# Performance work log

Measured on AMD Instinct MI355X. Metric: run time of the kernel, lower is better.

The kernel has to match this reference:

```python
"""Hybrid bidirectional encoder trunk (DEPTH layers) with parallel head groups.

Each layer: h = RMSNorm_pre(x); one combined input projection of h is partitioned into
  [pool input u | pool gate zp | q | k | v | attention gate za];
  head group A: multi-scale centred pooling mixer (4 channel groups, windows 2/4/8/16,
    cumulative-sum means minus the token, per-group linear map, per-channel scale), gated by silu(zp);
  head group B: bidirectional differential attention (4 heads, two softmax maps per head,
    rotary positions, learned lambda, per-head RMSNorm, (1 - lambda_init) scaling), gated by silu(za);
  the two group outputs are concatenated and mapped by one output projection;
  x = x + RMSNorm_post(out).
The same parameter arrays process two request groups:
  x_prompt (BATCH, SEQ, D_MODEL) -> y_prompt (BATCH, SEQ, D_MODEL)
  x_sample (DEC_BATCH, DEC_SEQ, D_MODEL) -> y_sample (DEC_BATCH, DEC_SEQ, D_MODEL)
"""
import math
import jax, jax.numpy as jnp
from jax import lax

D_MODEL = 1024
BATCH = 2
SEQ = 16384
DEPTH = 2
DEC_BATCH = 8
DEC_SEQ = 4096

MIX_WIDTH = D_MODEL
POOL_WIDTH = MIX_WIDTH // 2
ATTN_WIDTH = MIX_WIDTH - POOL_WIDTH
POOL_WINDOWS = (2, 4, 8, 16)
N_POOL_GROUPS = len(POOL_WINDOWS)
POOL_GROUP_DIM = POOL_WIDTH // N_POOL_GROUPS
DIFF_HEAD_DIM = 64
N_HEADS = ATTN_WIDTH // (2 * DIFF_HEAD_DIM)
V_HEAD_DIM = 2 * DIFF_HEAD_DIM
ROPE_THETA = 10000.0
Q_BLOCK = 128
NORM_EPS = 1e-6
SUBLN_EPS = 1e-5
IN_WIDTH = 2 * POOL_WIDTH + 4 * ATTN_WIDTH
SPLIT_POINTS = (POOL_WIDTH, 2 * POOL_WIDTH, 2 * POOL_WIDTH + ATTN_WIDTH,
                2 * POOL_WIDTH + 2 * ATTN_WIDTH, 2 * POOL_WIDTH + 3 * ATTN_WIDTH)


def rms_norm(x, g, eps=NORM_EPS):
    xf = x.astype(jnp.float32)
    y = xf * lax.rsqrt(jnp.mean(xf * xf, axis=-1, keepdims=True) + eps)
    return (y * g.astype(jnp.float32)).astype(x.dtype)


def rope(x, S):
    dh = x.shape[-1]
    pos = jnp.arange(S, dtype=jnp.float32)
    inv_freq = ROPE_THETA ** (-jnp.arange(0, dh, 2, dtype=jnp.float32) / dh)
    ang = pos[:, None] * inv_freq[None, :]
    cos = jnp.concatenate([jnp.cos(ang), jnp.cos(ang)], -1)[None, :, None, None, :].astype(x.dtype)
    sin = jnp.concatenate([jnp.sin(ang), jnp.sin(ang)], -1)[None, :, None, None, :].astype(x.dtype)
    x1, x2 = jnp.split(x, 2, axis=-1)
    return x * cos + jnp.concatenate([-x2, x1], axis=-1) * sin


def multiscale_pool(u, pool_w, pool_scale):
    B, S, _ = u.shape
    uf = u.astype(jnp.float32).reshape(B, S, N_POOL_GROUPS, POOL_GROUP_DIM)
    cs = jnp.concatenate([jnp.zeros((B, 1, N_POOL_GROUPS, POOL_GROUP_DIM), jnp.float32),
                          jnp.cumsum(uf, axis=1)], axis=1)
    t = jnp.arange(S)
    means = []
    for g, w in enumerate(POOL_WINDOWS):
        lo = jnp.clip(t - w // 2, 0, S)
        hi = jnp.clip(t - w // 2 + w, 0, S)
        csg = cs[:, :, g]
        s = jnp.take(csg, hi, axis=1) - jnp.take(csg, lo, axis=1)
        means.append(s / (hi - lo).astype(jnp.float32)[None, :, None])
    diff = (jnp.stack(means, axis=2) - uf).astype(u.dtype)
    out = jnp.einsum('bsgc,gcd->bsgd', diff, pool_w).reshape(B, S, POOL_WIDTH)
    return out * pool_scale


def diff_attention(q, k, v, lam, subln_g, lambda_init):
    B, S, H, _, dh = q.shape
    nblk = S // Q_BLOCK
    qb = q.reshape(B, nblk, Q_BLOCK, H, 2, dh).transpose(1, 0, 2, 3, 4, 5)
    scale = dh ** -0.5

    def block(qblk):
        s = jnp.einsum('bqhcd,bkhcd->bhcqk', qblk, k,
                       preferred_element_type=jnp.float32) * scale
        p = jax.nn.softmax(s, axis=-1)
        a = p[:, :, 0] - lam * p[:, :, 1]
        return jnp.einsum('bhqk,bkhe->bqhe', a.astype(v.dtype), v)

    o = lax.map(block, qb)
    o = o.transpose(1, 0, 2, 3, 4).reshape(B, S, H, V_HEAD_DIM)
    o = rms_norm(o, subln_g, SUBLN_EPS) * (1.0 - lambda_init)
    return o.reshape(B, S, ATTN_WIDTH)


def layer(x, l, pre_g, w_in, pool_w, pool_scale, lq1, lk1, lq2, lk2, subln_g, w_out, post_g):
    B, S, _ = x.shape
    h = rms_norm(x, pre_g)
    proj = h @ w_in
    u, zp, q, k, v, za = jnp.split(proj, SPLIT_POINTS, axis=-1)
    pool_out = multiscale_pool(u, pool_w, pool_scale) * jax.nn.silu(zp)
    q = rope(q.reshape(B, S, N_HEADS, 2, DIFF_HEAD_DIM), S)
    k = rope(k.reshape(B, S, N_HEADS, 2, DIFF_HEAD_DIM), S)
    v = v.reshape(B, S, N_HEADS, V_HEAD_DIM)
    lambda_init = 0.8 - 0.6 * math.exp(-0.3 * l)
    lam = (jnp.exp(jnp.sum(lq1.astype(jnp.float32) * lk1.astype(jnp.float32)))
           - jnp.exp(jnp.sum(lq2.astype(jnp.float32) * lk2.astype(jnp.float32)))
           + lambda_init)
    attn_out = diff_attention(q, k, v, lam, subln_g, lambda_init) * jax.nn.silu(za)
    y = jnp.concatenate([pool_out, attn_out], axis=-1) @ w_out
    return x + rms_norm(y, post_g)


def trunk(x, pre_norm_g, w_in, pool_w, pool_scale, lambda_q1, lambda_k1,
          lambda_q2, lambda_k2, subln_g, w_out, post_norm_g):
    for l in range(DEPTH):
        x = layer(x, l, pre_norm_g[l], w_in[l], pool_w[l], pool_scale[l],
                  lambda_q1[l], lambda_k1[l], lambda_q2[l], lambda_k2[l],
                  subln_g[l], w_out[l], post_norm_g[l])
    return x


def setup_inputs(seed: int = 0) -> dict:
    key = jax.random.key(seed)
    ks = jax.random.split(key, 14)
    f32 = jnp.float32
    return {
        "x_prompt": jax.random.normal(ks[0], (BATCH, SEQ, D_MODEL), f32),
        "x_sample": jax.random.normal(ks[1], (DEC_BATCH, DEC_SEQ, D_MODEL), f32),
        "pre_norm_g": 1.0 + 0.02 * jax.random.normal(ks[2], (DEPTH, D_MODEL), f32),
        "w_in": jax.random.normal(ks[3], (DEPTH, D_MODEL, IN_WIDTH), f32) * D_MODEL ** -0.5,
        "pool_w": jax.random.normal(ks[4], (DEPTH, N_POOL_GROUPS, POOL_GROUP_DIM, POOL_GROUP_DIM), f32) * POOL_GROUP_DIM ** -0.5,
        "pool_scale": 1.0 + 0.02 * jax.random.normal(ks[5], (DEPTH, POOL_WIDTH), f32),
        "lambda_q1": 0.1 * jax.random.normal(ks[6], (DEPTH, DIFF_HEAD_DIM), f32),
        "lambda_k1": 0.1 * jax.random.normal(ks[7], (DEPTH, DIFF_HEAD_DIM), f32),
        "lambda_q2": 0.1 * jax.random.normal(ks[8], (DEPTH, DIFF_HEAD_DIM), f32),
        "lambda_k2": 0.1 * jax.random.normal(ks[9], (DEPTH, DIFF_HEAD_DIM), f32),
        "subln_g": 1.0 + 0.02 * jax.random.normal(ks[10], (DEPTH, V_HEAD_DIM), f32),
        "w_out": jax.random.normal(ks[11], (DEPTH, MIX_WIDTH, D_MODEL), f32) * MIX_WIDTH ** -0.5,
        "post_norm_g": 1.0 + 0.02 * jax.random.normal(ks[12], (DEPTH, D_MODEL), f32),
    }


def reference(x_prompt, x_sample, pre_norm_g, w_in, pool_w, pool_scale, lambda_q1, lambda_k1,
              lambda_q2, lambda_k2, subln_g, w_out, post_norm_g):
    y_prompt = trunk(x_prompt, pre_norm_g, w_in, pool_w, pool_scale, lambda_q1, lambda_k1,
                     lambda_q2, lambda_k2, subln_g, w_out, post_norm_g)
    y_sample = trunk(x_sample, pre_norm_g, w_in, pool_w, pool_scale, lambda_q1, lambda_k1,
                     lambda_q2, lambda_k2, subln_g, w_out, post_norm_g)
    return (y_prompt, y_sample)
```

## Files before the change

### kernel.hip

```cpp
#include <hip/hip_runtime.h>
#include <hip/hip_cooperative_groups.h>
#include <cstdio>
#include <cstdint>
namespace cg = cooperative_groups;

#ifndef REP_ATT
#define REP_ATT 0
#endif
#ifndef REP_POST
#define REP_POST 0
#endif
#ifndef REP_GEMM
#define REP_GEMM 0
#endif
#ifndef MK_MULTI
#define MK_MULTI 0
#endif

typedef unsigned short bf16_t;
using bf16x8 = __attribute__((ext_vector_type(8))) short;
using s16x4  = __attribute__((ext_vector_type(4))) short;
using f32x16 = __attribute__((ext_vector_type(16))) float;
using f32x4  = __attribute__((ext_vector_type(4))) float;
using u32x4  = __attribute__((ext_vector_type(4))) unsigned;
using u32x2  = __attribute__((ext_vector_type(2))) unsigned;

#define XCD_BAR_WORDS 3456
constexpr int NT_THREADS = 512;
constexpr int T_TOK = 65536, TP = 32768, DM = 1024, NPROJ = 3072, DEPTH = 2;
constexpr int S_P = 16384, S_S = 4096;
constexpr int C_ZP = 0, C_ZA = 512, C_U = 1024, C_Q = 1536, C_K = 2048, C_V = 2560;
constexpr int LDX = 2048;
constexpr float QSCALE = 0.125f * 1.4426950408889634f;
constexpr size_t SHM_BYTES = 131072 + 4096;

struct Params {
  const float* xp; const float* xs; const float* pre_g; const float* w_in; const float* pool_w; const float* pool_scale;
  const float* lq1; const float* lk1; const float* lq2; const float* lk2; const float* subln_g; const float* w_out; const float* post_g;
  float* out; bf16_t* WinT; bf16_t* WoutT; bf16_t* proj; float* rinv; float* rope; float* lam; float* kmax2; unsigned* bar;
};

#define SBAR() __builtin_amdgcn_sched_barrier(0)
__device__ __forceinline__ unsigned cvtpk(float lo, float hi) {
  unsigned r; asm volatile("v_cvt_pk_bf16_f32 %0, %1, %2" : "=v"(r) : "v"(lo), "v"(hi)); return r;
}
__device__ __forceinline__ float bf2f(unsigned short b) { return __uint_as_float(((unsigned)b) << 16); }
__device__ __forceinline__ float bflo(unsigned w) { return __uint_as_float(w << 16); }
__device__ __forceinline__ float bfhi(unsigned w) { return __uint_as_float(w & 0xffff0000u); }
__device__ __forceinline__ bf16_t f2bf(float f) { return (bf16_t)(cvtpk(f, 0.f) & 0xffffu); }
__host__ __device__ __forceinline__ int perm32(int rho) { const int n = rho >> 4, i = rho & 15; return 8 * (i >> 2) + 4 * n + (i & 3); }
__device__ __forceinline__ float silu(float z) { return z * __builtin_amdgcn_rcpf(1.f + __builtin_amdgcn_exp2f(-1.4426950408889634f * z)); }
__device__ __forceinline__ int opaque_tid() { int t = threadIdx.x; asm volatile("" : "+v"(t)); return t; }
__device__ __forceinline__ float wave_sum(float v) {
#pragma unroll
  for (int o = 32; o >= 1; o >>= 1) v += __shfl_xor(v, o);
  return v;
}

__device__ __forceinline__ int src_col_in(int s) {
  const int type = s >> 9, within = s & 511;
  if (type == 0) return 512 + within;
  if (type == 1) return 2560 + within;
  if (type == 5) return 2048 + within;
  const int p = within & 63, wcl = p >> 5, fq = (p >> 3) & 3, n = (p >> 2) & 1, jj = p & 3;
  const int d = wcl * 16 + fq * 4 + jj + 32 * n;
  return (type == 3 ? 1024 : 1536) + (within & ~63) + d;
}

__device__ void phase0(const Params& p, char* shm) {
  const int tid = opaque_tid(), nth = blockDim.x;
  float* tile = (float*)shm;
  float* Wt = tile + 64 * 65 + 32;
  float* Pw = Wt + 64 * 128;
  constexpr int NT_U = DEPTH * 8 * 16, NT_IN = DEPTH * 40 * 16, NT_OUT = DEPTH * 16 * 16;
  for (int it = blockIdx.x; it < NT_U + NT_IN + NT_OUT; it += gridDim.x) {
    __syncthreads();
    if (it < NT_U + NT_IN) {
      int l, n0, k0; const bool isu = it < NT_U;
      if (isu) { l = it / 128; const int r = it % 128; n0 = C_U + (r / 16) * 64; k0 = (r % 16) * 64; }
      else { const int i2 = it - NT_U; l = i2 / 640; const int r = i2 % 640; int nt = r / 16; if (nt >= 16) nt += 8; n0 = nt * 64; k0 = (r % 16) * 64; }
      const float* W = p.w_in + (size_t)l * DM * NPROJ; const float* g = p.pre_g + l * DM;
      if (isu) {
        const int gi = (n0 - C_U) >> 7, d0 = (n0 - C_U) & 127;
        for (int e = tid; e < 64 * 128; e += nth) { const int c = e & 127, kk = e >> 7; Wt[e] = W[(size_t)(k0 + kk) * NPROJ + gi * 128 + c]; }
        for (int e = tid; e < 128 * 64; e += nth) { const int d = e & 63, c = e >> 6; Pw[e] = p.pool_w[((size_t)(l * 4 + gi) * 128 + c) * 128 + d0 + d]; }
        __syncthreads();
        for (int e = tid; e < 4096; e += nth) {
          const int nn = e & 63, kk = e >> 6, nrow = n0 + nn; const int s = (nrow & ~31) + perm32(nrow & 31), dl = s - n0;
          float a = 0.f;
#pragma unroll 8
          for (int c = 0; c < 128; ++c) a = fmaf(Wt[kk * 128 + c], Pw[c * 64 + dl], a);
          tile[kk * 65 + nn] = a * g[k0 + kk];
        }
      } else {
        for (int e = tid; e < 4096; e += nth) {
          const int nn = e & 63, kk = e >> 6, k = k0 + kk, nrow = n0 + nn;
          const int s = (nrow & ~31) + perm32(nrow & 31);
          tile[kk * 65 + nn] = W[(size_t)k * NPROJ + src_col_in(s)] * g[k];
        }
      }
      __syncthreads();
      bf16_t* O = p.WinT + (size_t)l * NPROJ * DM;
      for (int e = tid; e < 4096; e += nth) { const int kk = e & 63, nn = e >> 6; O[(size_t)(n0 + nn) * DM + k0 + kk] = f2bf(tile[kk * 65 + nn]); }
    } else {
      const int it2 = it - NT_U - NT_IN, l = it2 / 256, r = it2 % 256, n0 = (r / 16) * 64, k0 = (r % 16) * 64;
      const float* W = p.w_out + (size_t)l * DM * DM;
      for (int e = tid; e < 4096; e += nth) {
        const int nn = e & 63, kk = e >> 6, nrow = n0 + nn; const int s = (nrow & ~31) + perm32(nrow & 31);
        tile[kk * 65 + nn] = W[(size_t)(k0 + kk) * DM + s];
      }
      __syncthreads();
      bf16_t* O = p.WoutT + (size_t)l * DM * DM;
      for (int e = tid; e < 4096; e += nth) { const int kk = e & 63, nn = e >> 6; O[(size_t)(n0 + nn) * DM + k0 + kk] = f2bf(tile[kk * 65 + nn]); }
    }
  }
  if (blockIdx.x == 0) {
    for (int i = tid; i < XCD_BAR_WORDS; i += nth) p.bar[i] = 0u;
    if (tid < DEPTH * 160) p.kmax2[tid] = 0.f;
    if (tid < 32) { const double c = exp(-(double)tid * (9.210340371976184 / 32.0)) * 0.15915494309189535; const float h = (float)c; p.rope[2 * tid] = h; p.rope[2 * tid + 1] = (float)(c - (double)h); }
    if (tid >= 64 && tid < 64 + 64 * DEPTH) {
      const int l = (tid >> 6) - 1, i = tid & 63;
      float a = p.lq1[l * 64 + i] * p.lk1[l * 64 + i], b = p.lq2[l * 64 + i] * p.lk2[l * 64 + i];
      a = wave_sum(a); b = wave_sum(b);
      const float li = 0.8f - 0.6f * expf(-0.3f * (float)l);
      if (i == 0) p.lam[l] = expf(a) - expf(b) + li;
    }
  }
  const int wid = tid >> 6, lane = tid & 63, nw = nth >> 6;
  for (int row = blockIdx.x * nw + wid; row < T_TOK; row += gridDim.x * nw) {
    const float* xr = row < TP ? p.xp + (size_t)row * DM : p.xs + (size_t)(row - TP) * DM;
    bf16_t* xo = (bf16_t*)p.out + (size_t)row * LDX;
    float ss = 0.f;
#pragma unroll
    for (int i = 0; i < 4; ++i) {
      const f32x4 v = *(const f32x4*)(xr + i * 256 + lane * 4);
      ss += v[0] * v[0] + v[1] * v[1] + v[2] * v[2] + v[3] * v[3];
      u32x2 w = {cvtpk(v[0], v[1]), cvtpk(v[2], v[3])};
      *(u32x2*)(xo + i * 256 + lane * 4) = w;
    }
    ss = wave_sum(ss);
    if (lane == 0) p.rinv[row] = __builtin_amdgcn_rsqf(ss * (1.f / DM) + 1e-6f);
  }
}

namespace gm {
constexpr int BM = 256, BK = 64, HALF = 128, NXCD = 8, WGM = 8, HT = HALF * BK;
__device__ __forceinline__ int lds_byte(int r, int c) { int st = (r >> 4) * 2 + (c >> 5), rr = r & 15, cc = c & 31, ob = rr * 64 + cc * 2; return st * 1024 + (ob ^ (((ob >> 9) & 1) << 5)); }
__device__ __forceinline__ void stage_rc(int b, int& R, int& C) { int st = b / 1024, sb = b % 1024, swz = sb ^ (((sb >> 9) & 1) << 5); R = (st >> 1) * 16 + swz / 64; C = (st & 1) * 32 + (swz % 64) / 2; }

#define LAS __attribute__((address_space(3)))
template <class Epi>
__device__ __forceinline__ void gemm_phase(const bf16_t* __restrict__ A, const int lda, const bf16_t* __restrict__ Bt, const int N, const Epi& E, char* shmc) {
  constexpr int K = 1024, nt = K / BK, HTB = HALF * BK * 2;
  LAS unsigned char* lds = (LAS unsigned char*)shmc;
  const int tid = opaque_tid(), wid = __builtin_amdgcn_readfirstlane(tid >> 6), lane = tid & 63, wr = wid >> 2, wc = wid & 3, fr = lane & 15, fq = lane >> 4;
  unsigned voffA[2], voffB[2];
#pragma unroll
  for (int i = 0; i < 2; ++i) { int R, C; stage_rc(tid * 16 + i * 8192, R, C); voffA[i] = (unsigned)(R * lda + C) * 2u; voffB[i] = (unsigned)(R * K + C) * 2u; }
  const size_t kstep = (size_t)(BK * 2);
  const size_t hstepA = (size_t)HALF * lda * 2, hstepB = (size_t)HALF * K * 2;
// ... 56 lines not shown
    }
    if (wr == 0) PG8_BAR;
    E(acc, cpm, cpn, wr, wc, fr, fq);
    if (!has_next) break;
#pragma unroll
    for (int a = 0; a < 2; ++a)
#pragma unroll
      for (int b = 0; b < 2; ++b)
#pragma unroll
        for (int m = 0; m < 4; ++m)
#pragma unroll
          for (int n = 0; n < 2; ++n) acc[a][b][m][n] = (f32x4){0.f, 0.f, 0.f, 0.f};
    cpm = npm; cpn = npn; cA = nA; cB = nB; ++ui;
    if (wr == 1) PG8_BAR;
  }
  PG8_WAIT_V(0);
  PG8_BAR;
#undef PG8_SA
#undef PG8_SB
#undef PG8_STAGE
#undef PG8_LDA
#undef PG8_LDB
#undef PG8_MMA
}

struct EpiIn {
  const float* rinv; const float* rope; bf16_t* proj; float* kmax2;
  __device__ __forceinline__ void operator()(const f32x4 (&acc)[2][2][4][2], int pm, int pn, int wr, int wc, int fr, int fq) const {
    const bool isrope = (pn >= 6 && pn <= 9); const float qs = (pn == 6 || pn == 7) ? QSCALE : 1.f;
    const bool isk = (pn == 8 || pn == 9);
    float kmx[2] = {0.f, 0.f};
    float ch[4], cl[4];
    if (isrope) {
#pragma unroll
      for (int jj = 0; jj < 4; ++jj) { const int i = (wc & 1) * 16 + fq * 4 + jj; ch[jj] = rope[2 * i]; cl[jj] = rope[2 * i + 1]; }
    }
#pragma unroll
    for (int ai = 0; ai < 2; ++ai)
#pragma unroll
      for (int m = 0; m < 4; ++m) {
        const int row = pm * BM + ai * HALF + wr * 64 + m * 16 + fr;
        const float ri = rinv[row];
        float cs[4], sn[4];
        if (isrope) {
          const float pos = (float)(row < TP ? (row & (S_P - 1)) : (row & (S_S - 1)));
#pragma unroll
          for (int jj = 0; jj < 4; ++jj) {
            const float h = pos * ch[jj], e = fmaf(pos, ch[jj], -h) + pos * cl[jj];
            const float rev = (h - floorf(h)) + e;
            sn[jj] = __builtin_amdgcn_sinf(rev); cs[jj] = __builtin_amdgcn_cosf(rev);
          }
        }
        bf16_t* rowp = proj + (size_t)row * NPROJ + pn * BM + wc * 32 + 8 * fq;
#pragma unroll
        for (int bj = 0; bj < 2; ++bj) {
          f32x4 v0 = acc[ai][bj][m][0] * ri, v1 = acc[ai][bj][m][1] * ri;
          if (isrope) {
#pragma unroll
            for (int jj = 0; jj < 4; ++jj) { const float a = v0[jj], b = v1[jj]; v0[jj] = (a * cs[jj] - b * sn[jj]) * qs; v1[jj] = (b * cs[jj] + a * sn[jj]) * qs; }
          }
          u32x4 w; w.x = cvtpk(v0[0], v0[1]); w.y = cvtpk(v0[2], v0[3]); w.z = cvtpk(v1[0], v1[1]); w.w = cvtpk(v1[2], v1[3]);
          *(u32x4*)(rowp + bj * HALF) = w;
          if (isk) { float ss = v0[0] * v0[0] + v0[1] * v0[1] + v0[2] * v0[2] + v0[3] * v0[3] + v1[0] * v1[0] + v1[1] * v1[1] + v1[2] * v1[2] + v1[3] * v1[3];
            ss += __shfl_xor(ss, 16); ss += __shfl_xor(ss, 32); kmx[bj] = fmaxf(kmx[bj], ss); }
        }
      }
    if (isk) {
      const int row0 = pm * BM, sq = row0 < TP ? (row0 >> 14) : 2 + ((row0 - TP) >> 12);
#pragma unroll
      for (int bj = 0; bj < 2; ++bj) { float v = kmx[bj];
        v = fmaxf(v, __shfl_xor(v, 1)); v = fmaxf(v, __shfl_xor(v, 2)); v = fmaxf(v, __shfl_xor(v, 4)); v = fmaxf(v, __shfl_xor(v, 8));
        if ((fr | fq) == 0) atomicMax((unsigned*)(kmax2 + (sq * 4 + (pn - 8) * 2 + bj) * 4 + wc), __float_as_uint(v)); }
    }
  }
};
struct EpiOut {
  bf16_t* proj;
  __device__ __forceinline__ void operator()(const f32x4 (&acc)[2][2][4][2], int pm, int pn, int wr, int wc, int fr, int fq) const {
#pragma unroll
    for (int ai = 0; ai < 2; ++ai)
#pragma unroll
      for (int m = 0; m < 4; ++m) {
        const int row = pm * BM + ai * HALF + wr * 64 + m * 16 + fr;
        float* rowp = (float*)(proj + (size_t)row * NPROJ + C_U) + pn * BM + wc * 32 + 8 * fq;
#pragma unroll
        for (int bj = 0; bj < 2; ++bj) { *(f32x4*)(rowp + bj * HALF) = acc[ai][bj][m][0]; *(f32x4*)(rowp + bj * HALF + 4) = acc[ai][bj][m][1]; }
      }
  }
};
}

__device__ __forceinline__ void bf8_to_f(const u32x4 w, float* v) {
  v[0] = bflo(w.x); v[1] = bfhi(w.x); v[2] = bflo(w.y); v[3] = bfhi(w.y); v[4] = bflo(w.z); v[5] = bfhi(w.z); v[6] = bflo(w.w); v[7] = bfhi(w.w);
}
__device__ void pool_phase(const Params& p, int l, bool dry = false) {
  const int tid = opaque_tid(), c8 = tid & 63, tq = tid >> 6;
  const int g = c8 >> 4, hw = 1 << g;
  const float* sc = p.pool_scale + l * 512 + c8 * 8;
  float scl[8];
#pragma unroll
  for (int e = 0; e < 8; ++e) scl[e] = sc[e];
  for (int ch = blockIdx.x; ch < T_TOK / 128; ch += gridDim.x) {
    const int t0 = ch * 128 + tq * 16;
    const int S = t0 < TP ? S_P : S_S, pos0 = t0 & (S - 1), s0 = t0 - pos0;
    const bf16_t* ub = p.proj + (size_t)s0 * NPROJ + C_U + c8 * 8;
    float sum[8] = {0, 0, 0, 0, 0, 0, 0, 0};
#pragma unroll
    for (int j = 0; j < 16; ++j) {
      const int r = pos0 - hw + j; const bool ok = (j < 2 * hw) && r >= 0 && r < S; const int rc = min(max(r, 0), S - 1);
      float v[8]; bf8_to_f(*(const u32x4*)(ub + (size_t)rc * NPROJ), v); const float m = ok ? 1.f : 0.f;
#pragma unroll
      for (int e = 0; e < 8; ++e) sum[e] = fmaf(m, v[e], sum[e]);
    }
#pragma unroll
    for (int i4 = 0; i4 < 16; i4 += 4) {
      u32x4 wu[4], wz[4], wa[4], wsb[4];
#pragma unroll
      for (int q = 0; q < 4; ++q) {
        const int pos = pos0 + i4 + q, ra = pos + hw, rs = pos - hw;
        wu[q] = *(const u32x4*)(ub + (size_t)pos * NPROJ);
        wz[q] = *(const u32x4*)(p.proj + (size_t)(t0 + i4 + q) * NPROJ + C_ZP + c8 * 8);
        wa[q] = *(const u32x4*)(ub + (size_t)min(ra, S - 1) * NPROJ); wsb[q] = *(const u32x4*)(ub + (size_t)max(rs, 0) * NPROJ);
      }
#pragma unroll
      for (int q = 0; q < 4; ++q) {
        const int pos = pos0 + i4 + q, t = t0 + i4 + q;
        const int lo = max(pos - hw, 0), hi = min(pos + hw, S);
        const float inv = 1.f / (float)(hi - lo);
        float uc[8], z[8], va[8], vs[8], o[8];
        bf8_to_f(wu[q], uc); bf8_to_f(wz[q], z);
#pragma unroll
        for (int e = 0; e < 8; ++e) o[e] = (sum[e] * inv - uc[e]) * scl[e] * silu(z[e]);
        const u32x4 w = {cvtpk(o[0], o[1]), cvtpk(o[2], o[3]), cvtpk(o[4], o[5]), cvtpk(o[6], o[7])};
        if (!dry) *(u32x4*)(p.proj + (size_t)t * NPROJ + C_ZP + c8 * 8) = w;
        const int ra = pos + hw, rs = pos - hw; const float ma = ra < S ? 1.f : 0.f, ms = rs >= 0 ? 1.f : 0.f;
        bf8_to_f(wa[q], va); bf8_to_f(wsb[q], vs);
#pragma unroll
        for (int e = 0; e < 8; ++e) sum[e] = fmaf(ma, va[e], fmaf(-ms, vs[e], sum[e]));
      }
    }
  }
}

namespace at {
constexpr int KVBLK = 64, LDK = NPROJ;
constexpr size_t SHM_V = KVBLK * 128 * 2, SHM_K = KVBLK * 128 * 2;
constexpr float THRL = 11.5f;
#define KSWZ(row, colB) ((row) * 256 + ((colB) ^ (((row) & 7) << 4)))
__device__ __forceinline__ int crow(int r, int hi) { return (r & 3) + 8 * (r >> 2) + 4 * hi; }
template <bool SH> __device__ __forceinline__ void partialSM(f32x16& p0, f32x16& p1, float& m_reg, float& mn, float& alpha) {
  if constexpr (!SH) {
    alpha = 1.f;
#pragma unroll
    for (int r = 0; r < 16; ++r) p0[r] = __builtin_amdgcn_exp2f(p0[r]);
    return;
  }
  float pmax = p0[0];
#pragma unroll
  for (int r = 1; r < 16; ++r) pmax = fmaxf(pmax, p0[r]);
#pragma unroll
  for (int r = 0; r < 16; ++r) pmax = fmaxf(pmax, p1[r]);
  { auto rr = __builtin_amdgcn_permlane32_swap(__float_as_uint(pmax), __float_as_uint(pmax), false, false);
    pmax = fmaxf(__uint_as_float(rr[0]), __uint_as_float(rr[1])); }
  if (__builtin_expect(__all(pmax - m_reg <= THRL), 1)) { mn = m_reg; alpha = 1.f; }
  else { mn = fmaxf(m_reg, pmax); alpha = __builtin_amdgcn_exp2f(m_reg - mn); m_reg = mn; }
#pragma unroll
  for (int r = 0; r < 16; ++r) p0[r] = p0[r] - mn;
#pragma unroll
  for (int r = 0; r < 16; ++r) p1[r] = p1[r] - mn;
#pragma unroll
  for (int r = 0; r < 16; ++r) p0[r] = __builtin_amdgcn_exp2f(p0[r]);
}
template <bool SH> __device__ __forceinline__ void finishSM(f32x16& p0, f32x16& p1, float alpha, float& l_reg, bf16x8& pa0, bf16x8& pa1, bf16x8& pa2, bf16x8& pa3) {
#pragma unroll
  for (int r = 0; r < 16; ++r) p1[r] = __builtin_amdgcn_exp2f(p1[r]);
  float ps = 0;
#pragma unroll
  for (int r = 0; r < 16; ++r) ps += p0[r];
#pragma unroll
  for (int r = 0; r < 16; ++r) ps += p1[r];
  { auto rr = __builtin_amdgcn_permlane32_swap(__float_as_uint(ps), __float_as_uint(ps), false, false);
    ps = __uint_as_float(rr[0]) + __uint_as_float(rr[1]); }
  if constexpr (SH) l_reg = l_reg * alpha + ps; else l_reg += ps;
#define PK4(P, BASE, OUT) do { unsigned a0 = cvtpk(P[BASE + 0], P[BASE + 1]), a1 = cvtpk(P[BASE + 2], P[BASE + 3]);   \
    unsigned b0 = cvtpk(P[BASE + 4], P[BASE + 5]), b1 = cvtpk(P[BASE + 6], P[BASE + 7]);                              \
    auto r0 = __builtin_amdgcn_permlane32_swap(a0, b0, false, false); auto r1 = __builtin_amdgcn_permlane32_swap(a1, b1, false, false); \
    u32x4 w = {r0[0], r1[0], r0[1], r1[1]}; OUT = *reinterpret_cast<bf16x8*>(&w); } while (0)
  PK4(p0, 0, pa0); PK4(p0, 8, pa1); PK4(p1, 0, pa2); PK4(p1, 8, pa3);
#undef PK4
}
__device__ __forceinline__ void qkt(f32x16& p0, f32x16& p1, const char* Ks, const bf16x8* qr, int r32, int hi, int mapB) {
  p0 = f32x16{}; p1 = f32x16{};
#pragma unroll
  for (int d0 = 0; d0 < 4; ++d0) { const int cb = (d0 * 16 + hi * 8) * 2 + mapB;
    bf16x8 b0 = *reinterpret_cast<const bf16x8*>(Ks + KSWZ(r32, cb));
    bf16x8 b1 = *reinterpret_cast<const bf16x8*>(Ks + KSWZ(32 + r32, cb));
    p0 = __builtin_amdgcn_mfma_f32_32x32x16_bf16(b0, qr[d0], p0, 0, 0, 0);
    p1 = __builtin_amdgcn_mfma_f32_32x32x16_bf16(b1, qr[d0], p1, 0, 0, 0); }
}
__device__ __forceinline__ int v_st(int k, int c) { const int kk = (k & ~0xC) | ((k & 4) << 1) | ((k & 8) >> 1); return ((kk >> 3) * 4 + (c >> 5)) * 512 + ((kk & 7) * 32 + (c & 31)) * 2; }
__device__ __forceinline__ int v_rd_base(int lane) { return ((lane & 3) << 3) | (((lane >> 2) & 3) << 6) | (((lane >> 4) & 1) << 5) | (((lane >> 5) & 1) << 8); }
constexpr int v_rd_off(int d0, int ks, int half) { return d0 * 512 + ks * 4096 + half * 2048; }
template <int OFF> __device__ __forceinline__ s16x4 tr_read(int vb) {
  s16x4 r; asm volatile("ds_read_b64_tr_b16 %0, %1 offset:%2" : "=&v"(r) : "v"(vb), "i"(OFF) : "memory"); return r;
}
template <int D0> __device__ __forceinline__ void pv_one(f32x16& od, int vb, bf16x8 pa0, bf16x8 pa1, bf16x8 pa2, bf16x8 pa3) {
  const s16x4 l0 = tr_read<v_rd_off(D0, 0, 0)>(vb), h0 = tr_read<v_rd_off(D0, 0, 1)>(vb), l1 = tr_read<v_rd_off(D0, 1, 0)>(vb), h1 = tr_read<v_rd_off(D0, 1, 1)>(vb);
  const s16x4 l2 = tr_read<v_rd_off(D0, 2, 0)>(vb), h2 = tr_read<v_rd_off(D0, 2, 1)>(vb), l3 = tr_read<v_rd_off(D0, 3, 0)>(vb), h3 = tr_read<v_rd_off(D0, 3, 1)>(vb);
  asm volatile("s_waitcnt lgkmcnt(0)" ::: "memory"); SBAR();
#define PK(L, H) (bf16x8){L[0], L[1], L[2], L[3], H[0], H[1], H[2], H[3]}
  od = __builtin_amdgcn_mfma_f32_32x32x16_bf16(pa0, PK(l0, h0), od, 0, 0, 0);
  od = __builtin_amdgcn_mfma_f32_32x32x16_bf16(pa1, PK(l1, h1), od, 0, 0, 0);
  od = __builtin_amdgcn_mfma_f32_32x32x16_bf16(pa2, PK(l2, h2), od, 0, 0, 0);
  od = __builtin_amdgcn_mfma_f32_32x32x16_bf16(pa3, PK(l3, h3), od, 0, 0, 0);
#undef PK
}
__device__ __forceinline__ void pv_d0(f32x16* o, int vb, bf16x8 pa0, bf16x8 pa1, bf16x8 pa2, bf16x8 pa3) {
  pv_one<0>(o[0], vb, pa0, pa1, pa2, pa3); pv_one<1>(o[1], vb, pa0, pa1, pa2, pa3); pv_one<2>(o[2], vb, pa0, pa1, pa2, pa3); pv_one<3>(o[3], vb, pa0, pa1, pa2, pa3);
}

template <bool SH> __device__ __forceinline__ void attn_unit(bf16_t* __restrict__ proj, int tok0, int kv0, int seq, int h, float lam, float oscale, const float* __restrict__ subg, char* lds, bool dry) {
  const int tid = opaque_tid(), wid = tid >> 6, lane = tid & 63, r32 = lane & 31, hi = lane >> 5;
  const int wq = wid & 3, mp = wid >> 2, mapB = mp * 128;
  char* V_lds = lds; char* K_lds = lds + 2 * SHM_V;
  float* ws = (float*)(lds + 2 * SHM_V + 2 * SHM_K) + wid * 64; float* li_l = ws; float* al_l = ws + 32;
  const bf16_t* Kh = proj + (size_t)kv0 * NPROJ + C_K + h * 128;
  const bf16_t* Vh = proj + (size_t)kv0 * NPROJ + C_V + h * 128;
  float m_reg = -1e30f, l_reg = 0; f32x16 o[4] = {}; bf16x8 qr[4];
  const bf16_t* Qw = proj + (size_t)(tok0 + wq * 32 + r32) * NPROJ + C_Q + h * 128 + mp * 64 + hi * 8;
#pragma unroll
  for (int d0 = 0; d0 < 4; ++d0) qr[d0] = *reinterpret_cast<const bf16x8*>(Qw + d0 * 16);
  const int sr = tid >> 4, sc = (tid & 15) * 8, vst0 = v_st(sr, sc), vst1 = v_st(32 + sr, sc);
  const int vb0 = (int)(uintptr_t)V_lds + v_rd_base(lane);
  struct { bf16x8 vs0, vs1, ks0, ks1; } sr_[2];
#define LD8(ptr) (*reinterpret_cast<const bf16x8*>(ptr))
#define SLOAD(i, k0) do { sr_[i].vs0 = LD8(&Vh[(size_t)((k0) + sr) * LDK + sc]); sr_[i].vs1 = LD8(&Vh[(size_t)((k0) + 32 + sr) * LDK + sc]); \
    sr_[i].ks0 = LD8(&Kh[(size_t)((k0) + sr) * LDK + sc]); sr_[i].ks1 = LD8(&Kh[(size_t)((k0) + 32 + sr) * LDK + sc]); } while (0)
#define SWRITE(b, i) do { *(bf16x8*)(V_lds + (b) * SHM_V + vst0) = sr_[i].vs0;          \
    *(bf16x8*)(V_lds + (b) * SHM_V + vst1) = sr_[i].vs1; int kc = sc * 2;               \
    *(bf16x8*)(K_lds + (b) * SHM_K + KSWZ(sr, kc)) = sr_[i].ks0;                       \
    *(bf16x8*)(K_lds + (b) * SHM_K + KSWZ(32 + sr, kc)) = sr_[i].ks1; } while (0)
#define SWAIT() asm volatile("s_waitcnt vmcnt(4)" ::: "memory")
#define RESC(a) do { if (SH && __any((a) < 1.f)) { if (hi == 0) al_l[r32] = (a); asm volatile("s_waitcnt lgkmcnt(0)" ::: "memory"); \
    _Pragma("unroll") for (int d = 0; d < 4; ++d) _Pragma("unroll") for (int r = 0; r < 16; ++r) o[d][r] *= al_l[crow(r, hi)]; } } while (0)
  f32x16 pA0, pA1, pB0, pB1; float mnA, mnB, alA, alB; bf16x8 pa0, pa1, pa2, pa3; const int NT = seq / KVBLK;
  constexpr int SE = 0, SO = 1;
  SLOAD(SE, 0); asm volatile("s_waitcnt vmcnt(0)" ::: "memory"); SWRITE(0, SE); __syncthreads();
  qkt(pA0, pA1, K_lds, qr, r32, hi, mapB); partialSM<SH>(pA0, pA1, m_reg, mnA, alA);
  SLOAD(SO, KVBLK); if (2 < NT) SLOAD(SE, 2 * KVBLK);
  SWAIT(); SWRITE(1, SO); __syncthreads();
  for (int j = 1; j + 1 < NT; j += 2) {
    SBAR(); qkt(pB0, pB1, K_lds + SHM_K, qr, r32, hi, mapB);
    finishSM<SH>(pA0, pA1, alA, l_reg, pa0, pa1, pa2, pa3); SBAR();
    SLOAD(SO, (j + 2) * KVBLK); SBAR();
    pv_d0(o, vb0, pa0, pa1, pa2, pa3); partialSM<SH>(pB0, pB1, m_reg, mnB, alB);
    __syncthreads(); SWAIT(); SWRITE(0, SE);
    RESC(alB); __syncthreads();
    SBAR(); qkt(pA0, pA1, K_lds, qr, r32, hi, mapB);
    finishSM<SH>(pB0, pB1, alB, l_reg, pa0, pa1, pa2, pa3); SBAR();
    if (j + 3 < NT) SLOAD(SE, (j + 3) * KVBLK); SBAR();
    pv_d0(o, vb0 + (int)SHM_V, pa0, pa1, pa2, pa3); partialSM<SH>(pA0, pA1, m_reg, mnA, alA);
    __syncthreads(); SWAIT(); SWRITE(1, SO);
    RESC(alA); __syncthreads();
  }
  SBAR(); qkt(pB0, pB1, K_lds + SHM_K, qr, r32, hi, mapB);
  finishSM<SH>(pA0, pA1, alA, l_reg, pa0, pa1, pa2, pa3); SBAR();
  pv_d0(o, vb0, pa0, pa1, pa2, pa3); partialSM<SH>(pB0, pB1, m_reg, mnB, alB);
  __syncthreads(); RESC(alB);
  finishSM<SH>(pB0, pB1, alB, l_reg, pa0, pa1, pa2, pa3); SBAR();
  pv_d0(o, vb0 + (int)SHM_V, pa0, pa1, pa2, pa3);
  if (hi == 0) li_l[r32] = l_reg; asm volatile("s_waitcnt lgkmcnt(0)" ::: "memory");
  float rli[16];
#pragma unroll
  for (int r = 0; r < 16; ++r) rli[r] = __builtin_amdgcn_rcpf(li_l[crow(r, hi)]);
  __syncthreads();
  float* X = (float*)lds;
  if (mp == 1) {
#pragma unroll
    for (int d = 0; d < 4; ++d)
#pragma unroll
      for (int r = 0; r < 16; ++r) X[(wq * 64 + d * 16 + r) * 64 + lane] = o[d][r] * rli[r] * lam;
  }
  __syncthreads();
  if (mp == 0) {
#pragma unroll
    for (int d = 0; d < 4; ++d)
#pragma unroll
      for (int r = 0; r < 16; ++r) { const int ix = (wq * 64 + d * 16 + r) * 64 + lane; X[ix] = o[d][r] * rli[r] - X[ix]; }
  }
  __syncthreads();
  {
    const int row = tid >> 2, dq = tid & 3, rl = row & 31, w = row >> 5, hh = (rl >> 2) & 1, r = (rl & 3) + 4 * (rl >> 3);
    const float* xb = X + (w * 64 + dq * 16 + r) * 64 + hh * 32;
    f32x4 a[8]; float ss = 0.f;
#pragma unroll
    for (int i = 0; i < 8; ++i) { a[i] = *(const f32x4*)(xb + i * 4); ss += a[i][0] * a[i][0] + a[i][1] * a[i][1] + a[i][2] * a[i][2] + a[i][3] * a[i][3]; }
    ss += __shfl_xor(ss, 1); ss += __shfl_xor(ss, 2);
    const float rn = __builtin_amdgcn_rsqf(ss * (1.f / 128.f) + 1e-5f) * oscale;
    bf16_t* zp = proj + (size_t)(tok0 + row) * NPROJ + C_ZA + h * 128 + dq * 32;
    const float* gg = subg + dq * 32;
#pragma unroll
    for (int i = 0; i < 4; ++i) {
      const u32x4 z = *(const u32x4*)(zp + i * 8);
      const f32x4 a0 = a[2 * i], a1 = a[2 * i + 1]; const f32x4 g0 = *(const f32x4*)(gg + i * 8), g1 = *(const f32x4*)(gg + i * 8 + 4);
      u32x4 wv;
      wv.x = cvtpk(a0[0] * rn * g0[0] * silu(bflo(z.x)), a0[1] * rn * g0[1] * silu(bfhi(z.x)));
      wv.y = cvtpk(a0[2] * rn * g0[2] * silu(bflo(z.y)), a0[3] * rn * g0[3] * silu(bfhi(z.y)));
      wv.z = cvtpk(a1[0] * rn * g1[0] * silu(bflo(z.z)), a1[1] * rn * g1[1] * silu(bfhi(z.z)));
      wv.w = cvtpk(a1[2] * rn * g1[2] * silu(bflo(z.w)), a1[3] * rn * g1[3] * silu(bfhi(z.w)));
      if (!dry) *(u32x4*)(zp + i * 8) = wv;
    }
  }
  __syncthreads();
#undef SLOAD
#undef SWRITE
#undef SWAIT
#undef RESC
#undef LD8
}

__device__ void attn_phase(const Params& p, int l, char* lds, bool dry = false) {
  const float lam = p.lam[l];
  const float oscale = 1.f - (0.8f - 0.6f * expf(-0.3f * (float)l));
  const float* subg = p.subln_g + l * 128;
  for (int u = blockIdx.x; u < 2048; u += gridDim.x) {
    int tok0, kv0, seq, h;
    if (u < 1024) { const int x = u & 7, j = u >> 3; const int b = x >> 2; h = x & 3; seq = S_P; kv0 = b * S_P; tok0 = kv0 + j * 128; }
    else { const int v = u - 1024, x = v & 7, j = v >> 3; const int pr = x * 4 + (j >> 5), b = pr >> 2; h = pr & 3; seq = S_S; kv0 = TP + b * S_S; tok0 = kv0 + (j & 31) * 128; }
    bool need;
    { const int tid = opaque_tid(), wid = tid >> 6, lane = tid & 63, r32 = lane & 31, hi = lane >> 5, wq = wid & 3, mp = wid >> 2;
      const int sq = tok0 < TP ? (tok0 >> 14) : 2 + ((tok0 - TP) >> 12);
      const float* km = p.kmax2 + ((l * 10 + sq) * 4 + h) * 4 + mp * 2;
      const float kmx = sqrtf(km[0] + km[1]) * 1.01f;
      const bf16_t* Qw = p.proj + (size_t)(tok0 + wq * 32 + r32) * NPROJ + C_Q + h * 128 + mp * 64 + hi * 8;
      float ss = 0.f;
#pragma unroll
      for (int d0 = 0; d0 < 4; ++d0) { const u32x4 w = *(const u32x4*)(Qw + d0 * 16);
        ss += bflo(w.x) * bflo(w.x) + bfhi(w.x) * bfhi(w.x) + bflo(w.y) * bflo(w.y) + bfhi(w.y) * bfhi(w.y) + bflo(w.z) * bflo(w.z) + bfhi(w.z) * bfhi(w.z) + bflo(w.w) * bflo(w.w) + bfhi(w.w) * bfhi(w.w); }
      ss += __shfl_xor(ss, 32);
      need = __any(!(sqrtf(ss) * kmx < 100.f)) != 0; }
    if (need) attn_unit<true>(p.proj, tok0, kv0, seq, h, lam, oscale, subg, lds, dry);
    else attn_unit<false>(p.proj, tok0, kv0, seq, h, lam, oscale, subg, lds, dry);
  }
}
}

__device__ void post_phase(const Params& p, int l) {
  const int tid = opaque_tid(), wid = tid >> 6, lane = tid & 63, nw = blockDim.x >> 6;
  const float* pg = p.post_g + l * DM;
  for (int row = blockIdx.x * nw + wid; row < T_TOK; row += gridDim.x * nw) {
    const float* yr = (const float*)(p.proj + (size_t)row * NPROJ + C_U);
    f32x4 y[4], x[4]; float ss = 0.f;
#pragma unroll
    for (int i = 0; i < 4; ++i) { y[i] = *(const f32x4*)(yr + i * 256 + lane * 4); ss += y[i][0] * y[i][0] + y[i][1] * y[i][1] + y[i][2] * y[i][2] + y[i][3] * y[i][3]; }
    bf16_t* xo = (bf16_t*)p.out + (size_t)row * LDX;
    if (l == 0) {
      const float* xr = row < TP ? p.xp + (size_t)row * DM : p.xs + (size_t)(row - TP) * DM;
#pragma unroll
      for (int i = 0; i < 4; ++i) x[i] = *(const f32x4*)(xr + i * 256 + lane * 4);
    } else {
#pragma unroll
      for (int i = 0; i < 4; ++i) {
        const u32x2 h = *(const u32x2*)(xo + i * 256 + lane * 4), lo = *(const u32x2*)(xo + DM + i * 256 + lane * 4);
        x[i][0] = bflo(h.x) + bflo(lo.x); x[i][1] = bfhi(h.x) + bfhi(lo.x); x[i][2] = bflo(h.y) + bflo(lo.y); x[i][3] = bfhi(h.y) + bfhi(lo.y);
      }
    }
    ss = wave_sum(ss);
    const float ry = __builtin_amdgcn_rsqf(ss * (1.f / DM) + 1e-6f);
    float s2 = 0.f;
#pragma unroll
    for (int i = 0; i < 4; ++i) {
      const f32x4 g = *(const f32x4*)(pg + i * 256 + lane * 4);
#pragma unroll
      for (int e = 0; e < 4; ++e) { x[i][e] = x[i][e] + y[i][e] * ry * g[e]; s2 += x[i][e] * x[i][e]; }
    }
    if (l == DEPTH - 1) {
      float* orow = p.out + (size_t)row * DM;
#pragma unroll
      for (int i = 0; i < 4; ++i) *(f32x4*)(orow + i * 256 + lane * 4) = x[i];
    } else {
      s2 = wave_sum(s2);
      if (lane == 0) p.rinv[row] = __builtin_amdgcn_rsqf(s2 * (1.f / DM) + 1e-6f);
#pragma unroll
      for (int i = 0; i < 4; ++i) {
        const unsigned h0 = cvtpk(x[i][0], x[i][1]), h1 = cvtpk(x[i][2], x[i][3]);
        const unsigned l0 = cvtpk(x[i][0] - bflo(h0), x[i][1] - bfhi(h0)), l1 = cvtpk(x[i][2] - bflo(h1), x[i][3] - bfhi(h1));
        *(u32x2*)(xo + i * 256 + lane * 4) = (u32x2){h0, h1}; *(u32x2*)(xo + DM + i * 256 + lane * 4) = (u32x2){l0, l1};
      }
    }
  }
}


#define XB_TMO      128
#define XB_XCNT(j)  (256  + 64 * (j))
#define XB_XSUB(j)  (1280 + 64 * (j))
#define XB_XGEN(j)  (2304 + 64 * (j))
#define XB_TOP      3328
#define XB_TOPGEN   3392
#define XB_SPIN_CAP (1u << 22)
#define XLAS __attribute__((address_space(3)))
__device__ __forceinline__ unsigned xb_ld(unsigned* p)              { return __hip_atomic_load(p, __ATOMIC_RELAXED, __HIP_MEMORY_SCOPE_AGENT); }
__device__ __forceinline__ unsigned xb_add(unsigned* p, unsigned v) { return __hip_atomic_fetch_add(p, v, __ATOMIC_RELAXED, __HIP_MEMORY_SCOPE_AGENT); }
__device__ __forceinline__ unsigned xb_xcc_id() { return (unsigned)__builtin_amdgcn_s_getreg((3 << 11) | 20) & 0xFu; }
#define XB_SPIN(cond, bar) do { unsigned _sp = 0; while (cond) { __builtin_amdgcn_s_sleep(1); \
    if ((++_sp & 255u) == 0u) { if (xb_ld(&(bar)[XB_TMO])) break; if (_sp > XB_SPIN_CAP) { atomicAdd(&(bar)[XB_TMO], 1u); break; } } } } while (0)
struct XcdBarrier { unsigned* bar; unsigned x; volatile XLAS unsigned* st; };
__device__ __forceinline__ XcdBarrier xcd_barrier_post(unsigned* bar, volatile XLAS unsigned* st) {
  XcdBarrier b; b.bar = bar; b.x = xb_xcc_id(); b.st = st;
  if (threadIdx.x == 0) (void)xb_add(&bar[XB_XCNT(b.x)], 1u);
  return b;
}
__device__ __forceinline__ void xcd_barrier_complete(unsigned* bar, unsigned x, unsigned& nloc, unsigned& nx) {
  const unsigned G = gridDim.x * gridDim.y * gridDim.z;
  unsigned sum, cnt, mine, sp = 0u;
  for (;;) {
    sum = 0u; cnt = 0u; mine = 0u;
#pragma unroll
    for (unsigned j = 0; j < 16; ++j) { const unsigned c = xb_ld(&bar[XB_XCNT(j)]); sum += c; cnt += (c > 0u) ? 1u : 0u; mine = (j == x) ? c : mine; }
    if (sum == G) break;
    __builtin_amdgcn_s_sleep(1);
    if ((++sp & 255u) == 0u) { if (xb_ld(&bar[XB_TMO])) break; if (sp > XB_SPIN_CAP) { atomicAdd(&bar[XB_TMO], 1u); break; } }
  }
  nloc = mine > 0u ? mine : 1u; nx = cnt > 0u ? cnt : 1u;
}
__device__ __forceinline__ void xcd_barrier(const XcdBarrier& b) {
  asm volatile("s_waitcnt vmcnt(0)" ::: "memory");
  __syncthreads();
  if (threadIdx.x == 0) {
    unsigned* bar = b.bar;
    __builtin_amdgcn_s_waitcnt(0);
    unsigned nloc = b.st[0], nx = b.st[1];
    if (nloc == 0u) { xcd_barrier_complete(bar, b.x, nloc, nx); b.st[0] = nloc; b.st[1] = nx; }
    const unsigned old = xb_add(&bar[XB_XSUB(b.x)], 1u);
    const unsigned gen = old / nloc;
    if (old + 1u == (gen + 1u) * nloc) {
      __builtin_amdgcn_fence(__ATOMIC_RELEASE, "agent");
      asm volatile("s_waitcnt vmcnt(0)" ::: "memory");
      const unsigned og = xb_add(&bar[XB_TOP], 1u);
      const unsigned tg = og / nx;
      if (og + 1u == (tg + 1u) * nx) xb_add(&bar[XB_TOPGEN], 1u);
      else XB_SPIN(xb_ld(&bar[XB_TOPGEN]) == tg, bar);
      __builtin_amdgcn_fence(__ATOMIC_ACQUIRE, "agent");
      xb_add(&bar[XB_XGEN(b.x)], 1u);
      asm volatile("s_waitcnt vmcnt(0)" ::: "memory");
    } else {
      XB_SPIN(xb_ld(&bar[XB_XGEN(b.x)]) == gen, bar);
      __builtin_amdgcn_fence(__ATOMIC_ACQUIRE, "agent");
      asm volatile("s_waitcnt vmcnt(0)" ::: "memory");
    }
  }
  __syncthreads();
}

__device__ __forceinline__ void run_phase(const Params& p, int ph, char* shm) {
  if (ph == 0) { phase0(p, shm); return; }
  const int l = (ph - 1) >> 2, s = (ph - 1) & 3;
  if (s == 0) { gm::EpiIn e{p.rinv, p.rope, p.proj, p.kmax2 + l * 160}; gm::gemm_phase(( const bf16_t*)p.out, LDX, p.WinT + (size_t)l * NPROJ * DM, NPROJ, e, shm); }
  else if (s == 1) { pool_phase(p, l); at::attn_phase(p, l, shm); }
  else if (s == 2) { gm::EpiOut e{p.proj}; gm::gemm_phase(p.proj, NPROJ, p.WoutT + (size_t)l * DM * DM, DM, e, shm); }
  else post_phase(p, l);
}

#if MK_MULTI
template <int S> __global__ void __launch_bounds__(NT_THREADS, 1) k_phase(Params p, int l) {
  extern __shared__ __attribute__((aligned(16))) char shm[];
  if (S == 0) phase0(p, shm); else run_phase(p, 1 + 4 * l + (S - 1), shm);
}
#else
__global__ void __launch_bounds__(NT_THREADS, 1) k_mega(Params p) {
  extern __shared__ __attribute__((aligned(16))) char shm[];
// ... 84 lines not shown
```

Before: 6.602 ms.

## Stream K/V tiles via direct global-to-LDS DMA into a 4-slot ring with staggered waves

Replaces the register-staged K/V loads and LDS writes in the attention unit with global_load_lds DMA into a four-buffer LDS ring, using precomputed swizzled source offsets. Warps are split into two groups running phase-shifted schedules (one starts with PV while the other does QK^T), so that MFMA and softmax work from different waves interleave. Exponentials for both score halves move into partialSM. This is meant to cut VGPR pressure and load latency, but it enlarges the LDS footprint and relies on the new offset permutations matching the existing read layouts.

New measurement: 6.385 ms. -3.3%, faster.

```diff
diff --git a/kernel.hip b/kernel.hip
--- a/kernel.hip
+++ b/kernel.hip
@@ -6,6 +6,9 @@
 
 #ifndef REP_ATT
 #define REP_ATT 0
+#endif
+#ifndef STAGGER_MAP
+#define STAGGER_MAP 1
 #endif
 #ifndef REP_POST
 #define REP_POST 0
@@ -368,7 +371,7 @@
   if constexpr (!SH) {
     alpha = 1.f;
 #pragma unroll
-    for (int r = 0; r < 16; ++r) p0[r] = __builtin_amdgcn_exp2f(p0[r]);
+    for (int r = 0; r < 16; ++r) { p0[r] = __builtin_amdgcn_exp2f(p0[r]); p1[r] = __builtin_amdgcn_exp2f(p1[r]); }
     return;
   }
   float pmax = p0[0];
@@ -385,11 +388,9 @@
 #pragma unroll
   for (int r = 0; r < 16; ++r) p1[r] = p1[r] - mn;
 #pragma unroll
-  for (int r = 0; r < 16; ++r) p0[r] = __builtin_amdgcn_exp2f(p0[r]);
+  for (int r = 0; r < 16; ++r) { p0[r] = __builtin_amdgcn_exp2f(p0[r]); p1[r] = __builtin_amdgcn_exp2f(p1[r]); }
 }
 template <bool SH> __device__ __forceinline__ void finishSM(f32x16& p0, f32x16& p1, float alpha, float& l_reg, bf16x8& pa0, bf16x8& pa1, bf16x8& pa2, bf16x8& pa3) {
-#pragma unroll
-  for (int r = 0; r < 16; ++r) p1[r] = __builtin_amdgcn_exp2f(p1[r]);
   float ps = 0;
 #pragma unroll
   for (int r = 0; r < 16; ++r) ps += p0[r];
@@ -436,55 +437,66 @@
 }
 
 template <bool SH> __device__ __forceinline__ void attn_unit(bf16_t* __restrict__ proj, int tok0, int kv0, int seq, int h, float lam, float oscale, const float* __restrict__ subg, char* lds, bool dry) {
-  const int tid = opaque_tid(), wid = tid >> 6, lane = tid & 63, r32 = lane & 31, hi = lane >> 5;
+  const int tid = opaque_tid(), wid = __builtin_amdgcn_readfirstlane(tid >> 6), lane = tid & 63, r32 = lane & 31, hi = lane >> 5;
   const int wq = wid & 3, mp = wid >> 2, mapB = mp * 128;
-  char* V_lds = lds; char* K_lds = lds + 2 * SHM_V;
-  float* ws = (float*)(lds + 2 * SHM_V + 2 * SHM_K) + wid * 64; float* li_l = ws; float* al_l = ws + 32;
+  constexpr int RING = 32768, NRING = 4;
+  LAS char* ldsl = (LAS char*)lds;
+  float* ws = (float*)(lds + NRING * RING) + wid * 64; float* li_l = ws; float* al_l = ws + 32;
   const bf16_t* Kh = proj + (size_t)kv0 * NPROJ + C_K + h * 128;
   const bf16_t* Vh = proj + (size_t)kv0 * NPROJ + C_V + h * 128;
   float m_reg = -1e30f, l_reg = 0; f32x16 o[4] = {}; bf16x8 qr[4];
   const bf16_t* Qw = proj + (size_t)(tok0 + wq * 32 + r32) * NPROJ + C_Q + h * 128 + mp * 64 + hi * 8;
 #pragma unroll
   for (int d0 = 0; d0 < 4; ++d0) qr[d0] = *reinterpret_cast<const bf16x8*>(Qw + d0 * 16);
-  const int sr = tid >> 4, sc = (tid & 15) * 8, vst0 = v_st(sr, sc), vst1 = v_st(32 + sr, sc);
-  const int vb0 = (int)(uintptr_t)V_lds + v_rd_base(lane);
-  struct { bf16x8 vs0, vs1, ks0, ks1; } sr_[2];
-#define LD8(ptr) (*reinterpret_cast<const bf16x8*>(ptr))
-#define SLOAD(i, k0) do { sr_[i].vs0 = LD8(&Vh[(size_t)((k0) + sr) * LDK + sc]); sr_[i].vs1 = LD8(&Vh[(size_t)((k0) + 32 + sr) * LDK + sc]); \
-    sr_[i].ks0 = LD8(&Kh[(size_t)((k0) + sr) * LDK + sc]); sr_[i].ks1 = LD8(&Kh[(size_t)((k0) + 32 + sr) * LDK + sc]); } while (0)
-#define SWRITE(b, i) do { *(bf16x8*)(V_lds + (b) * SHM_V + vst0) = sr_[i].vs0;          \
-    *(bf16x8*)(V_lds + (b) * SHM_V + vst1) = sr_[i].vs1; int kc = sc * 2;               \
-    *(bf16x8*)(K_lds + (b) * SHM_K + KSWZ(sr, kc)) = sr_[i].ks0;                       \
-    *(bf16x8*)(K_lds + (b) * SHM_K + KSWZ(32 + sr, kc)) = sr_[i].ks1; } while (0)
-#define SWAIT() asm volatile("s_waitcnt vmcnt(4)" ::: "memory")
+  int offK[2], offV[2];
+#pragma unroll
+  for (int i = 0; i < 2; ++i) {
+    const int c = i * 512 + tid;
+    { const int row = c >> 4, pc = c & 15, scn = pc ^ (row & 7); offK[i] = row * LDK + scn * 8; }
+    { const int sub = c >> 5, kk = (sub >> 2) * 8 + ((c >> 2) & 7), col = (sub & 3) * 32 + (c & 3) * 8;
+      const int k = (kk & ~0xC) | ((kk & 4) << 1) | ((kk & 8) >> 1); offV[i] = k * LDK + col; }
+  }
+  const int vbb = (int)(uintptr_t)ldsl + 16384 + v_rd_base(lane);
+#define GLDS16(src, dst) __builtin_amdgcn_global_load_lds((const unsigned*)(src), (LAS unsigned*)(dst), 16, 0, 0)
+#define DMA(t, b) do { const bf16_t* kg_ = Kh + (size_t)(t) * (KVBLK * LDK); const bf16_t* vg_ = Vh + (size_t)(t) * (KVBLK * LDK); LAS char* d_ = ldsl + (b) * RING + wid * 1024; \
+    GLDS16(kg_ + offK[0], d_); GLDS16(kg_ + offK[1], d_ + 8192); GLDS16(vg_ + offV[0], d_ + 16384); GLDS16(vg_ + offV[1], d_ + 16384 + 8192); } while (0)
+#define KBUF(b) ((const char*)lds + (b) * RING)
+#define VBUF(b) (vbb + (b) * RING)
+#define LANDED() do { asm volatile("s_waitcnt vmcnt(0)" ::: "memory"); __syncthreads(); } while (0)
 #define RESC(a) do { if (SH && __any((a) < 1.f)) { if (hi == 0) al_l[r32] = (a); asm volatile("s_waitcnt lgkmcnt(0)" ::: "memory"); \
     _Pragma("unroll") for (int d = 0; d < 4; ++d) _Pragma("unroll") for (int r = 0; r < 16; ++r) o[d][r] *= al_l[crow(r, hi)]; } } while (0)
   f32x16 pA0, pA1, pB0, pB1; float mnA, mnB, alA, alB; bf16x8 pa0, pa1, pa2, pa3; const int NT = seq / KVBLK;
-  constexpr int SE = 0, SO = 1;
-  SLOAD(SE, 0); asm volatile("s_waitcnt vmcnt(0)" ::: "memory"); SWRITE(0, SE); __syncthreads();
-  qkt(pA0, pA1, K_lds, qr, r32, hi, mapB); partialSM<SH>(pA0, pA1, m_reg, mnA, alA);
-  SLOAD(SO, KVBLK); if (2 < NT) SLOAD(SE, 2 * KVBLK);
-  SWAIT(); SWRITE(1, SO); __syncthreads();
-  for (int j = 1; j + 1 < NT; j += 2) {
-    SBAR(); qkt(pB0, pB1, K_lds + SHM_K, qr, r32, hi, mapB);
-    finishSM<SH>(pA0, pA1, alA, l_reg, pa0, pa1, pa2, pa3); SBAR();
-    SLOAD(SO, (j + 2) * KVBLK); SBAR();
-    pv_d0(o, vb0, pa0, pa1, pa2, pa3); partialSM<SH>(pB0, pB1, m_reg, mnB, alB);
-    __syncthreads(); SWAIT(); SWRITE(0, SE);
-    RESC(alB); __syncthreads();
-    SBAR(); qkt(pA0, pA1, K_lds, qr, r32, hi, mapB);
+#define BLK_X(N0, N1, P0, P1, alP, t) do { SBAR(); qkt(N0, N1, KBUF((t) & 3), qr, r32, hi, mapB); finishSM<SH>(P0, P1, alP, l_reg, pa0, pa1, pa2, pa3); SBAR(); } while (0)
+#define BLK_Y(C0, C1, mnC, alC, t) do { pv_d0(o, VBUF((t) & 3), pa0, pa1, pa2, pa3); partialSM<SH>(C0, C1, m_reg, mnC, alC); RESC(alC); } while (0)
+  const int ty = STAGGER_MAP ? mp : (wid & 1);
+  DMA(0, 0); LANDED();
+  DMA(1, 1);
+  if (ty == 0) {
+    qkt(pA0, pA1, KBUF(0), qr, r32, hi, mapB); partialSM<SH>(pA0, pA1, m_reg, mnA, alA);
+    LANDED();
+    for (int j = 1; j + 1 < NT; j += 2) {
+      DMA(j + 1, (j + 1) & 3); BLK_X(pB0, pB1, pA0, pA1, alA, j); BLK_Y(pB0, pB1, mnB, alB, j - 1); LANDED();
+      DMA(j + 2, (j + 2) & 3); BLK_X(pA0, pA1, pB0, pB1, alB, j + 1); BLK_Y(pA0, pA1, mnA, alA, j); LANDED();
+    }
+    BLK_X(pB0, pB1, pA0, pA1, alA, NT - 1); BLK_Y(pB0, pB1, mnB, alB, NT - 2);
     finishSM<SH>(pB0, pB1, alB, l_reg, pa0, pa1, pa2, pa3); SBAR();
-    if (j + 3 < NT) SLOAD(SE, (j + 3) * KVBLK); SBAR();
-    pv_d0(o, vb0 + (int)SHM_V, pa0, pa1, pa2, pa3); partialSM<SH>(pA0, pA1, m_reg, mnA, alA);
-    __syncthreads(); SWAIT(); SWRITE(1, SO);
-    RESC(alA); __syncthreads();
-  }
-  SBAR(); qkt(pB0, pB1, K_lds + SHM_K, qr, r32, hi, mapB);
-  finishSM<SH>(pA0, pA1, alA, l_reg, pa0, pa1, pa2, pa3); SBAR();
-  pv_d0(o, vb0, pa0, pa1, pa2, pa3); partialSM<SH>(pB0, pB1, m_reg, mnB, alB);
-  __syncthreads(); RESC(alB);
-  finishSM<SH>(pB0, pB1, alB, l_reg, pa0, pa1, pa2, pa3); SBAR();
-  pv_d0(o, vb0 + (int)SHM_V, pa0, pa1, pa2, pa3);
+    pv_d0(o, VBUF((NT - 1) & 3), pa0, pa1, pa2, pa3);
+  } else {
+    qkt(pA0, pA1, KBUF(0), qr, r32, hi, mapB);
+    LANDED();
+    DMA(2, 2); partialSM<SH>(pA0, pA1, m_reg, mnA, alA); BLK_X(pB0, pB1, pA0, pA1, alA, 1); LANDED();
+    for (int j = 2; j + 2 < NT; j += 2) {
+      DMA(j + 1, (j + 1) & 3); BLK_Y(pB0, pB1, mnB, alB, j - 2); BLK_X(pA0, pA1, pB0, pB1, alB, j); LANDED();
+      DMA(j + 2, (j + 2) & 3); BLK_Y(pA0, pA1, mnA, alA, j - 1); BLK_X(pB0, pB1, pA0, pA1, alA, j + 1); LANDED();
+    }
+    DMA(NT - 1, (NT - 1) & 3); BLK_Y(pB0, pB1, mnB, alB, NT - 4); BLK_X(pA0, pA1, pB0, pB1, alB, NT - 2); LANDED();
+    BLK_Y(pA0, pA1, mnA, alA, NT - 3); BLK_X(pB0, pB1, pA0, pA1, alA, NT - 1);
+    BLK_Y(pB0, pB1, mnB, alB, NT - 2);
+    finishSM<SH>(pB0, pB1, alB, l_reg, pa0, pa1, pa2, pa3); SBAR();
+    pv_d0(o, VBUF((NT - 1) & 3), pa0, pa1, pa2, pa3);
+  }
+#undef BLK_X
+#undef BLK_Y
   if (hi == 0) li_l[r32] = l_reg; asm volatile("s_waitcnt lgkmcnt(0)" ::: "memory");
   float rli[16];
 #pragma unroll
@@ -528,11 +540,12 @@
     }
   }
   __syncthreads();
-#undef SLOAD
-#undef SWRITE
-#undef SWAIT
+#undef DMA
+#undef GLDS16
+#undef KBUF
+#undef VBUF
+#undef LANDED
 #undef RESC
-#undef LD8
 }
 
 __device__ void attn_phase(const Params& p, int l, char* lds, bool dry = false) {
```
